# Kernel tuning notes

Hardware: AMD Instinct MI355X
Metric: run time of the kernel (lower is better)

The kernel has to match this reference:

```python
import math
import jax, jax.numpy as jnp
from jax import lax

D_MODEL = 1024
BATCH = 8
SEQ = 2048
DEPTH = 4
DEC_BATCH = 128
DEC_SEQ = 1
PAST_LEN = 16384

N_MIXERS = 3
LAYER_MIXER = tuple(i % N_MIXERS for i in range(DEPTH))
N_RET_LAYERS = LAYER_MIXER.count(0)
N_SSD_LAYERS = LAYER_MIXER.count(1)
N_HG_LAYERS = LAYER_MIXER.count(2)
EPS = 1e-6

RET_HEADS = D_MODEL // 256
RET_QK_DIM = D_MODEL // RET_HEADS
RET_V_DIM = 2 * RET_QK_DIM
RET_CHUNK = 128
ROPE_BASE = 10000.0

SSD_D_INNER = 2 * D_MODEL
SSD_HEAD_DIM = 64
SSD_HEADS = SSD_D_INNER // SSD_HEAD_DIM
SSD_GROUPS = 4
SSD_STATE = 128
SSD_CONV = 4
SSD_CONV_DIM = SSD_D_INNER + 2 * SSD_GROUPS * SSD_STATE
SSD_CHUNK = 128
DT_MIN = 0.001
DT_MAX = 0.1

HG_KEY_DIM = 128
HG_HEADS = D_MODEL // HG_KEY_DIM
HG_VAL_DIM = D_MODEL // HG_HEADS
HG_CHUNK = 64

D_FF = -(-8 * D_MODEL // (3 * 256)) * 256


def _rmsnorm(x, w=None):
    y = x * lax.rsqrt(jnp.mean(x * x, axis=-1, keepdims=True) + EPS)
    return y if w is None else y * w


def _rotary(x, pos):
    half = x.shape[-1] // 2
    inv = 1.0 / (ROPE_BASE ** (jnp.arange(half, dtype=jnp.float32) / half))
    ang = pos.astype(jnp.float32)[:, None] * inv[None, :]
    cos = jnp.cos(ang)[None, :, None, :]
    sin = jnp.sin(ang)[None, :, None, :]
    x1, x2 = x[..., :half], x[..., half:]
    return jnp.concatenate([x1 * cos - x2 * sin, x2 * cos + x1 * sin], axis=-1)


def _chunk_recurrence(q, k, v, log_a, h0, chunk):
    B, L = q.shape[0], q.shape[1]
    c = min(chunk, L)
    n = -(-L // c)
    pad = n * c - L

    def prep(t):
        t = t.astype(jnp.float32)
        if pad:
            t = jnp.pad(t, [(0, 0), (0, pad)] + [(0, 0)] * (t.ndim - 2))
        return jnp.moveaxis(t.reshape((B, n, c) + t.shape[2:]), 1, 0)

    qs, ks, vs, las = prep(q), prep(k), prep(v), prep(log_a)
    mask = jnp.tril(jnp.ones((c, c), dtype=bool))
    per_channel = log_a.ndim == 4

    def step(S, blk):
        qc, kc, vc, ac = blk
        cum = jnp.cumsum(ac, axis=1)
        tot = cum[:, -1]
        seg = cum[:, :, None] - cum[:, None]
        if per_channel:
            dec = jnp.exp(jnp.where(mask[None, :, :, None, None], seg, -jnp.inf))
            scores = jnp.einsum('bihk,bjhk,bijhk->bijh', qc, kc, dec)
            q_in = qc * jnp.exp(cum)
            k_out = kc * jnp.exp(tot[:, None] - cum)
            s_dec = jnp.exp(tot)[..., None]
        else:
            dec = jnp.exp(jnp.where(mask[None, :, :, None], seg, -jnp.inf))
            scores = jnp.einsum('bihk,bjhk->bijh', qc, kc) * dec
            q_in = qc * jnp.exp(cum)[..., None]
            k_out = kc * jnp.exp(tot[:, None] - cum)[..., None]
            s_dec = jnp.exp(tot)[..., None, None]
        o = jnp.einsum('bijh,bjhv->bihv', scores, vc) + jnp.einsum('bihk,bhkv->bihv', q_in, S)
        S = S * s_dec + jnp.einsum('bjhk,bjhv->bhkv', k_out, vc)
        return S, o

    S, o = lax.scan(step, h0.astype(jnp.float32), (qs, ks, vs, las))
    o = jnp.moveaxis(o, 0, 1).reshape((B, n * c) + o.shape[3:])[:, :L]
    return o, S


def _retention(h, pos, state, w_in, w_out):
    B, L, _ = h.shape
    qk = RET_HEADS * RET_QK_DIM
    vd = RET_HEADS * RET_V_DIM
    q, k, v, g = jnp.split(h @ w_in, [qk, 2 * qk, 2 * qk + vd], axis=-1)
    q = _rotary(q.reshape(B, L, RET_HEADS, RET_QK_DIM), pos)
    k = _rotary(k.reshape(B, L, RET_HEADS, RET_QK_DIM), pos) * (RET_QK_DIM ** -0.5)
    v = v.reshape(B, L, RET_HEADS, RET_V_DIM)
    log_gamma = jnp.log1p(-jnp.exp2(-5.0 - jnp.arange(RET_HEADS, dtype=jnp.float32)))
    log_a = jnp.broadcast_to(log_gamma, (B, L, RET_HEADS))
    o, new_state = _chunk_recurrence(q, k, v, log_a, state, RET_CHUNK)
    o = _rmsnorm(o).reshape(B, L, vd)
    return (jax.nn.silu(g) * o) @ w_out, new_state


def _ssd(h, state, conv_buf, w_in, conv_w, conv_b, dt_bias, a_log, d_skip, norm_w, w_out):
    B, L, _ = h.shape
    z, xbc, dt = jnp.split(h @ w_in, [SSD_D_INNER, SSD_D_INNER + SSD_CONV_DIM], axis=-1)
    xpad = jnp.concatenate([conv_buf.astype(jnp.float32), xbc], axis=1)
    conv = conv_b + sum(xpad[:, w:w + L] * conv_w[w] for w in range(SSD_CONV))
    new_buf = xpad[:, L:]
    xbc = jax.nn.silu(conv)
    gn = SSD_GROUPS * SSD_STATE
    xs, bm, cm = jnp.split(xbc, [SSD_D_INNER, SSD_D_INNER + gn], axis=-1)
    dt = jax.nn.softplus(dt + dt_bias)
    a = -jnp.exp(a_log.astype(jnp.float32))
    xs = xs.reshape(B, L, SSD_HEADS, SSD_HEAD_DIM)
    rep = SSD_HEADS // SSD_GROUPS
    bm = jnp.repeat(bm.reshape(B, L, SSD_GROUPS, SSD_STATE), rep, axis=2)
    cm = jnp.repeat(cm.reshape(B, L, SSD_GROUPS, SSD_STATE), rep, axis=2)
    y, new_state = _chunk_recurrence(cm, bm, xs * dt[..., None], dt * a, state, SSD_CHUNK)
    y = y + d_skip[:, None] * xs
    y = y.reshape(B, L, SSD_D_INNER) * jax.nn.silu(z)
    y = _rmsnorm(y.reshape(B, L, SSD_GROUPS, SSD_D_INNER // SSD_GROUPS)).reshape(B, L, SSD_D_INNER) * norm_w
    return y @ w_out, new_state, new_buf


def _hgrn2(h, state, lb, w_in, norm_w, w_out):
    B, L, _ = h.shape
    kd = HG_HEADS * HG_KEY_DIM
    vd = HG_HEADS * HG_VAL_DIM
    q, f, i, g = jnp.split(h @ w_in, [kd, 2 * kd, 2 * kd + vd], axis=-1)
    q = jax.nn.silu(q).reshape(B, L, HG_HEADS, HG_KEY_DIM) * (HG_KEY_DIM ** -0.5)
    f = lb + (1.0 - lb) * jax.nn.sigmoid(f)
    k = (1.0 - f).reshape(B, L, HG_HEADS, HG_KEY_DIM)
    log_a = jnp.log(f).reshape(B, L, HG_HEADS, HG_KEY_DIM)
    v = i.reshape(B, L, HG_HEADS, HG_VAL_DIM)
    o, new_state = _chunk_recurrence(q, k, v, log_a, state, HG_CHUNK)
    o = _rmsnorm(o, norm_w).reshape(B, L, vd) * jax.nn.silu(g)
    return o @ w_out, new_state


def _swiglu(h, w_in, w_out):
    gate, up = jnp.split(h @ w_in, 2, axis=-1)
    return (jax.nn.silu(gate) * up) @ w_out


def _trunk(x, c, pos0, h_ret, h_ssd, conv_buf, h_hg, p):
    B, L, _ = x.shape
    x = x.astype(jnp.float32)
    pos = pos0 + jnp.arange(L, dtype=jnp.int32)
    c_act = jax.nn.silu(c.astype(jnp.float32))
    lb = jnp.cumsum(jax.nn.softmax(p['hg_lb_logits'].astype(jnp.float32), axis=0), axis=0)
    lb = lb - lb[:1]
    new_ret, new_ssd, new_conv, new_hg = [], [], [], []
    for layer in range(DEPTH):
        mod = c_act @ p['w_ada'][layer] + p['b_ada'][layer]
        sh_m, sc_m, g_m, sh_f, sc_f, g_f = [m[:, None, :] for m in jnp.split(mod, 6, axis=-1)]
        h = _rmsnorm(x, p['norm_mix_pre'][layer]) * (1.0 + sc_m) + sh_m
        kind = LAYER_MIXER[layer]
        j = LAYER_MIXER[:layer].count(kind)
        if kind == 0:
            out, s = _retention(h, pos, h_ret[j], p['ret_w_in'][j], p['ret_w_out'][j])
            new_ret.append(s)
        elif kind == 1:
            out, s, buf = _ssd(h, h_ssd[j], conv_buf[j], p['ssd_w_in'][j], p['ssd_conv_w'][j],
                               p['ssd_conv_b'][j], p['ssd_dt_bias'][j], p['ssd_a_log'][j],
                               p['ssd_d'][j], p['ssd_norm'][j], p['ssd_w_out'][j])
            new_ssd.append(s)
            new_conv.append(buf)
        else:
            out, s = _hgrn2(h, h_hg[j], lb[layer], p['hg_w_in'][j], p['hg_norm'][j], p['hg_w_out'][j])
            new_hg.append(s)
        x = x + g_m * _rmsnorm(out, p['norm_mix_post'][layer])
        h = _rmsnorm(x, p['norm_ffn_pre'][layer]) * (1.0 + sc_f) + sh_f
        x = x + g_f * _rmsnorm(_swiglu(h, p['ffn_w_in'][layer], p['ffn_w_out'][layer]), p['norm_ffn_post'][layer])
    return x, jnp.stack(new_ret), jnp.stack(new_ssd), jnp.stack(new_conv), jnp.stack(new_hg)


def setup_inputs(seed: int = 0) -> dict:
    key = jax.random.key(seed)
    keys = iter(jax.random.split(key, 32))

    def nrm(shape, scale):
        return scale * jax.random.normal(next(keys), shape, jnp.float32)

    def gain(shape):
        return 1.0 + nrm(shape, 0.05)

    D = D_MODEL
    ret_in = 2 * RET_HEADS * RET_QK_DIM + 2 * RET_HEADS * RET_V_DIM
    ssd_in = 2 * SSD_D_INNER + 2 * SSD_GROUPS * SSD_STATE + SSD_HEADS
    hg_in = 2 * HG_HEADS * HG_KEY_DIM + 2 * HG_HEADS * HG_VAL_DIM
    dt = jnp.exp(jax.random.uniform(next(keys), (N_SSD_LAYERS, SSD_HEADS), jnp.float32,
                                    math.log(DT_MIN), math.log(DT_MAX)))
    a_log = jnp.log(jax.random.uniform(next(keys), (N_SSD_LAYERS, SSD_HEADS), jnp.float32, 1.0, 16.0))
    return {
        'x_prompt': nrm((BATCH, SEQ, D), 1.0),
        'x_sample': nrm((DEC_BATCH, DEC_SEQ, D), 1.0),
        'c_prompt': nrm((BATCH, D), 1.0),
        'c_sample': nrm((DEC_BATCH, D), 1.0),
        'state_ret': nrm((N_RET_LAYERS, DEC_BATCH, RET_HEADS, RET_QK_DIM, RET_V_DIM), 0.1),
        'state_ssd': nrm((N_SSD_LAYERS, DEC_BATCH, SSD_HEADS, SSD_STATE, SSD_HEAD_DIM), 0.1),
        'state_conv': nrm((N_SSD_LAYERS, DEC_BATCH, SSD_CONV - 1, SSD_CONV_DIM), 1.0),
        'state_hgrn': nrm((N_HG_LAYERS, DEC_BATCH, HG_HEADS, HG_KEY_DIM, HG_VAL_DIM), 0.3),
        'w_ada': nrm((DEPTH, D, 6 * D), 0.5 * D ** -0.5),
        'b_ada': nrm((DEPTH, 6 * D), 0.1),
        'norm_mix_pre': gain((DEPTH, D)),
        'norm_mix_post': gain((DEPTH, D)),
        'norm_ffn_pre': gain((DEPTH, D)),
        'norm_ffn_post': gain((DEPTH, D)),
        'ret_w_in': nrm((N_RET_LAYERS, D, ret_in), D ** -0.5),
        'ret_w_out': nrm((N_RET_LAYERS, RET_HEADS * RET_V_DIM, D), (RET_HEADS * RET_V_DIM) ** -0.5),
        'ssd_w_in': nrm((N_SSD_LAYERS, D, ssd_in), D ** -0.5),
        'ssd_conv_w': nrm((N_SSD_LAYERS, SSD_CONV, SSD_CONV_DIM), SSD_CONV ** -0.5),
        'ssd_conv_b': nrm((N_SSD_LAYERS, SSD_CONV_DIM), 0.02),
        'ssd_dt_bias': dt + jnp.log(-jnp.expm1(-dt)),
        'ssd_a_log': a_log,
        'ssd_d': gain((N_SSD_LAYERS, SSD_HEADS)),
        'ssd_norm': gain((N_SSD_LAYERS, SSD_D_INNER)),
        'ssd_w_out': nrm((N_SSD_LAYERS, SSD_D_INNER, D), SSD_D_INNER ** -0.5),
        'hg_w_in': nrm((N_HG_LAYERS, D, hg_in), D ** -0.5),
        'hg_lb_logits': nrm((DEPTH, HG_HEADS * HG_KEY_DIM), 1.0),
# ... rest of the reference not shown
```

## Files before the change

### kernel.hip

```cpp
#include <hip/hip_runtime.h>
#include <cstdio>
#include <cstdint>
namespace pg8 {
#define PG8_LAS __attribute__((address_space(3)))
typedef unsigned short bf16_t;
typedef short bf16x8 __attribute__((ext_vector_type(8)));
typedef float f32x4 __attribute__((ext_vector_type(4)));
typedef unsigned u32x4 __attribute__((ext_vector_type(4)));
constexpr int BM = 256, BK = 64, HALF = 128, HTB = HALF * BK * 2  , STAGE_BYTES = 8 * HTB, NXCD = 8, WGM = 8;

__host__ __device__ __forceinline__ int lds_byte(int r, int c) { const int st = (r >> 4) * 2 + (c >> 5), rr = r & 15, cc = c & 31, ob = rr * 64 + cc * 2; return st * 1024 + (ob ^ (((ob >> 9) & 1) << 5)); }
__host__ __device__ __forceinline__ void stage_rc(int b, int& R, int& C) { const int st = b / 1024, sb = b % 1024, swz = sb ^ (((sb >> 9) & 1) << 5); R = (st >> 1) * 16 + swz / 64; C = (st & 1) * 32 + (swz % 64) / 2; }
__host__ __device__ __forceinline__ int perm32(int rho) { const int n = rho >> 4, i = rho & 15; return 8 * (i >> 2) + 4 * n + (i & 3); }

struct Unit { int pm, pn; };
struct Gemm { const bf16_t* A; const bf16_t* Bt; int M, N, K; };

struct StaticOrder {
    int nM, nN, nwg, G, c;
    __host__ __device__ void init(int M, int N, int G_, int c_) { nM = M / BM; nN = N / BM; nwg = nM * nN; G = G_; c = c_; }
    __host__ __device__ bool next(int i, Unit& u) const {
        const long L = (long)i * G + c; if (L >= nwg) return false;
        int wgid = (int)L; { const int q = nwg / NXCD, r = nwg % NXCD, xcd = wgid % NXCD, off = wgid / NXCD; wgid = (xcd < r ? xcd * (q + 1) : r * (q + 1) + (xcd - r) * q) + off; }
        const int nig = WGM * nN, gid = wgid / nig, fm = gid * WGM, gsz = (nM - fm) < WGM ? (nM - fm) : WGM;
// ... 150 lines not shown
constexpr size_t WS_WSSDIN = WS_WRETOUT + 8 * MiB;
constexpr size_t WS_WSSDOUT = WS_WSSDIN + 11 * MiB;
constexpr size_t WS_WHGIN = WS_WSSDOUT + 4 * MiB;
constexpr size_t WS_WHGOUT = WS_WHGIN + 8 * MiB;
constexpr size_t WS_WFFNIN = WS_WHGOUT + 2 * MiB;
constexpr size_t WS_WFFNOUT = WS_WFFNIN + 44 * MiB;
constexpr size_t WS_MOD = WS_WFFNOUT + 22 * MiB;
constexpr size_t WS_CACT = WS_MOD + 24 * MiB;
constexpr size_t WS_LB = WS_CACT + 512 * 1024;
constexpr size_t WS_H = WS_CACT + 1 * MiB;
constexpr size_t WS_PROJ = WS_H + 33 * MiB;
constexpr size_t WS_RO = WS_PROJ + 200 * MiB;
constexpr size_t WS_GO = WS_RO + 65 * MiB;
constexpr size_t WS_OUT = WS_GO + 65 * MiB;
constexpr size_t WS_ACT = WS_OUT + 33 * MiB;
constexpr size_t WS_END = WS_ACT + 89 * MiB;
constexpr size_t PJ_RET_Q = 0, PJ_RET_K = PJ_RET_Q + (size_t)MT * 1024 * 2, PJ_RET_V = PJ_RET_K + (size_t)MT * 1024 * 2, PJ_RET_SG = PJ_RET_V + (size_t)MT * 2048 * 2;
constexpr size_t PJ_SSD_SZ = 0, PJ_SSD_XBC = PJ_SSD_SZ + (size_t)MT * 2048 * 2, PJ_SSD_DT = PJ_SSD_XBC + (size_t)MT * 3072 * 2;
constexpr size_t PJ_HG_Q = 0, PJ_HG_LA = PJ_HG_Q + (size_t)MT * 1024 * 2, PJ_HG_V = PJ_HG_LA + (size_t)MT * 1024 * 4, PJ_HG_SG = PJ_HG_V + (size_t)MT * 1024 * 2;
static_assert(PJ_RET_SG + (size_t)MT * 2048 * 2 <= 200 * MiB && PJ_SSD_DT + (size_t)MT * 32 * 4 <= 200 * MiB && PJ_HG_SG + (size_t)MT * 1024 * 2 <= 200 * MiB, "proj map");
constexpr int CW_BAR = 4096;

constexpr size_t O_Y = 0;
constexpr size_t O_RETP = (size_t)MT * D;
constexpr size_t O_RETS = O_RETP + (size_t)2 * 8 * 4 * 256 * 512;
constexpr size_t O_SSDP = O_RETS + (size_t)2 * 128 * 4 * 256 * 512;
constexpr size_t O_SSDS = O_SSDP + (size_t)8 * 32 * 128 * 64;
constexpr size_t O_CONVP = O_SSDS + (size_t)128 * 32 * 128 * 64;
constexpr size_t O_CONVS = O_CONVP + (size_t)8 * 3 * 3072;
constexpr size_t O_HGP = O_CONVS + (size_t)128 * 3 * 3072;
constexpr size_t O_HGS = O_HGP + (size_t)8 * 8 * 128 * 128;
// ... 256 lines not shown
    }
    __syncthreads();
}
static_assert(8 * 128 * 128 <= SCR_BYTES, "skinny reduction buffer");

__device__ __forceinline__ int cond_of_row(int row) { return row < MPR ? (row >> 11) : (BP + row - MPR); }
struct RnParams { f32x4 gwp[4], a[4], sh[4]; };
template <int MODE>
__device__ __forceinline__ void rn_load_params(RnParams& P, const float* modr, const float* wpost, int goff, const float* wpre, int shoff, int scoff, int lane) {
#pragma unroll
    for (int j = 0; j < 4; ++j) { const int c = 4 * lane + 256 * j;
        if (MODE != 0) P.gwp[j] = *(const GAS f32x4*)(modr + goff + c) * *(const GAS f32x4*)(wpost + c);
        if (MODE != 2) { P.a[j] = *(const GAS f32x4*)(wpre + c) * (*(const GAS f32x4*)(modr + scoff + c) + 1.f); P.sh[j] = *(const GAS f32x4*)(modr + shoff + c); } }
}
template <int MODE>
__device__ __forceinline__ void rn_row(const RnParams& P, f32x4 (&x)[4], const v2u (&yw)[4], float* Xrow, bf16* Hrow, int lane) {
    if (MODE != 0) {
        f32x4 y[4]; float ss = 0.f;
#pragma unroll
        for (int j = 0; j < 4; ++j) { y[j] = (f32x4){bflo(yw[j].x), bfhi(yw[j].x), bflo(yw[j].y), bfhi(yw[j].y)}; ss += (y[j][0] * y[j][0] + y[j][1] * y[j][1]) + (y[j][2] * y[j][2] + y[j][3] * y[j][3]); }
        const float r1 = rsqrtf(wave_sum(ss) * (1.f / D) + EPS);
#pragma unroll
        for (int j = 0; j < 4; ++j) x[j] = x[j] + P.gwp[j] * (y[j] * r1);
    }
#pragma unroll
    for (int j = 0; j < 4; ++j) *(GAS f32x4*)(Xrow + 4 * lane + 256 * j) = x[j];
    if (MODE != 2) {
        float s2 = 0.f;
#pragma unroll
        for (int j = 0; j < 4; ++j) s2 += (x[j][0] * x[j][0] + x[j][1] * x[j][1]) + (x[j][2] * x[j][2] + x[j][3] * x[j][3]);
        const float r2 = rsqrtf(wave_sum(s2) * (1.f / D) + EPS);
#pragma unroll
        for (int j = 0; j < 4; ++j) *(GAS v2u*)(Hrow + 4 * lane + 256 * j) = pack4v((x[j] * r2) * P.a[j] + P.sh[j]);
    }
}
template <int MODE>
__device__ __forceinline__ void resnorm_phase(Frame& F, const float* xp, const float* xs, float* X, const bf16* Y, bf16* H, const float* MOD,
                                              const float* wpost, int goff, const float* wpre, int shoff, int scoff) {
    const int gw = F.vcu * NWAVES + F.wave, NGW = F.G * NWAVES, lane = F.lane;
    const int per = (MPR + NGW - 1) / NGW;
    RnParams P;
    for (int r0 = gw * per; r0 < MPR; r0 += NGW * per) {
        const int r1 = (r0 + per < MPR) ? r0 + per : MPR;
        int cond = r0 >> 11;
        rn_load_params<MODE>(P, MOD + (size_t)cond * NMODALL, wpost, goff, wpre, shoff, scoff, lane);
        f32x4 xn[4]; v2u yn[4];
        const float* src = (MODE == 0) ? xp : X;
#pragma unroll
        for (int j = 0; j < 4; ++j) { xn[j] = *(const GAS f32x4*)(src + (size_t)r0 * D + 4 * lane + 256 * j); yn[j] = (v2u){0u, 0u}; if (MODE != 0) yn[j] = *(const GAS v2u*)(Y + (size_t)r0 * D + 4 * lane + 256 * j); }
        for (int row = r0; row < r1; ++row) {
            f32x4 x[4]; v2u yw[4];
#pragma unroll
            for (int j = 0; j < 4; ++j) { x[j] = xn[j]; yw[j] = yn[j]; }
            if ((row >> 11) != cond) { cond = row >> 11; rn_load_params<MODE>(P, MOD + (size_t)cond * NMODALL, wpost, goff, wpre, shoff, scoff, lane); }
            if (row + 1 < r1) {
#pragma unroll
                for (int j = 0; j < 4; ++j) { xn[j] = *(const GAS f32x4*)(src + (size_t)(row + 1) * D + 4 * lane + 256 * j); if (MODE != 0) yn[j] = *(const GAS v2u*)(Y + (size_t)(row + 1) * D + 4 * lane + 256 * j); } }
            rn_row<MODE>(P, x, yw, X + (size_t)row * D, H + (size_t)row * D, lane);
        }
    }
    for (int row = MPR + gw; row < MT; row += NGW) {
        rn_load_params<MODE>(P, MOD + (size_t)cond_of_row(row) * NMODALL, wpost, goff, wpre, shoff, scoff, lane);
        f32x4 x[4]; v2u yw[4];
        const float* src = (MODE == 0) ? xs + (size_t)(row - MPR) * D : X + (size_t)row * D;
#pragma unroll
        for (int j = 0; j < 4; ++j) { x[j] = *(const GAS f32x4*)(src + 4 * lane + 256 * j); yw[j] = (v2u){0u, 0u}; if (MODE != 0) yw[j] = *(const GAS v2u*)(Y + (size_t)row * D + 4 * lane + 256 * j); }
        rn_row<MODE>(P, x, yw, X + (size_t)row * D, H + (size_t)row * D, lane);
    }
}
template <int MIX>
__device__ __forceinline__ void gatenorm_phase(Frame& F, const bf16* RO, const bf16* GATE, bf16* GO, const float* nw) {
    const int gw = F.vcu * NWAVES + F.wave, NGW = F.G * NWAVES, lane = F.lane;
    constexpr int W = (MIX == 2) ? 1024 : 2048, NJ = W / 512;
    const int per = (MPR + NGW - 1) / NGW;
    float wv[NJ][8];
#pragma unroll
    for (int j = 0; j < NJ; ++j)
#pragma unroll
        for (int e = 0; e < 8; ++e) { const int c = 8 * lane + 512 * j + e; wv[j][e] = (MIX == 1) ? nw[c] : ((MIX == 2) ? nw[c & 127] : 1.f); }
#pragma unroll 1
    for (int seg = 0; seg < 2; ++seg) {
        const int r0 = seg == 0 ? gw * per : MPR + gw;
// ... 47 lines not shown
__device__ __forceinline__ void rec_step(LAS unsigned char* lds, const int w, const int lane, f32x4 (&S)[Cf::KPW][Cf::VS / 16], const LAS float* cum, const OutFn& out, const int tok0) {
    constexpr int C = Cf::C, KD = Cf::KD, VS = Cf::VS, NIT = C / 16, NJT = C / 16, NVT = VS / 16, KSK = KD / 32, KSC = C / 32;
    constexpr int RSK = Cf::RSK, RSV = Cf::RSV, RSP = Cf::RSP;
    constexpr bool CH = Cf::CH;
    const int fr = lane & 15, fq = lane >> 4, q4 = fr >> 2, p4 = fr & 3;
    const unsigned lbase = (unsigned)(size_t)lds;
    constexpr int NP = NIT * NJT, PPW = (NP + 7) / 8, NO = NVT * NIT, OPW = (NO + 7) / 8;
    static_assert((NIT == 4 && NVT == 4) || (NP <= 8 && NO <= 8), "tile deal");
    constexpr bool SHQ = (NIT == 4) && !CH;
    const int it = (NIT == 4) ? (w & 3) : (w / NJT);
    f32x4 O[OPW];
    if constexpr (SHQ) {
        f32x4 p[2] = {(f32x4){0.f, 0.f, 0.f, 0.f}, (f32x4){0.f, 0.f, 0.f, 0.f}};
        f32x4 o2[2] = {(f32x4){0.f, 0.f, 0.f, 0.f}, (f32x4){0.f, 0.f, 0.f, 0.f}};
        const int j0 = w >> 2;
#pragma unroll
        for (int ks = 0; ks < KSK; ++ks) {
            const bf16x8 qf = *(const LAS bf16x8*)(lds + Cf::QA + (16 * it + fr) * RSK + (32 * ks + 8 * fq) * 2);
#pragma unroll
            for (int tt = 0; tt < 2; ++tt) { const int jt = j0 + 2 * tt;
                if (jt <= it) { const bf16x8 a = *(const LAS bf16x8*)(lds + Cf::KA + (16 * jt + fr) * RSK + (32 * ks + 8 * fq) * 2); p[tt] = MFMA16(a, qf, p[tt]); }
                const bf16x8 s = *(const LAS bf16x8*)(lds + Cf::ST + (16 * jt + fr) * RSK + (32 * ks + 8 * fq) * 2); o2[tt] = MFMA16(s, qf, o2[tt]); }
        }
        const int i = 16 * it + fr; const float ci = cum[i], ei = __expf(ci);
#pragma unroll
        for (int tt = 0; tt < 2; ++tt) { const int jt = j0 + 2 * tt;
#pragma unroll
            for (int r = 0; r < 4; ++r) { const int j = 16 * jt + 4 * fq + r; const float e = __expf(fminf(ci - cum[j], 0.f)); p[tt][r] = (j <= i) ? p[tt][r] * e : 0.f; }
            *(LAS v2u*)(lds + Cf::PM + (16 * it + fr) * RSP + (16 * jt + 4 * fq) * 2) = pack4v(p[tt]);
            O[tt] = o2[tt] * ei; }
    } else {
// ... 24 lines not shown
                for (int ks = 0; ks < KSK; ++ks) {
                    const bf16x8 a = *(const LAS bf16x8*)(lds + Cf::ST + (16 * vt + fr) * RSK + (32 * ks + 8 * fq) * 2);
                    const bf16x8 b = *(const LAS bf16x8*)(lds + Cf::QB + (16 * it3 + fr) * RSK + (32 * ks + 8 * fq) * 2);
                    o = MFMA16(a, b, o); }
                if (!CH) o = o * __expf(cum[16 * it3 + fr]);
                O[tt] = o; } }
    }
#pragma unroll
    for (int ki = 0; ki < Cf::KPW; ++ki) { const int kt = w + 8 * ki;
        if (!CH) { const float d = __expf(cum[C - 1]);
#pragma unroll
            for (int vt = 0; vt < NVT; ++vt) S[ki][vt] = S[ki][vt] * d; }
        else { const LAS float* ds = (const LAS float*)(lds + Cf::DS) + 16 * kt + 4 * fq; const f32x4 d = (f32x4){ds[0], ds[1], ds[2], ds[3]};
#pragma unroll
            for (int vt = 0; vt < NVT; ++vt) S[ki][vt] = S[ki][vt] * d; } }
    {
        s16x4 vl[KSC][NVT], vh[KSC][NVT], kl[KSC][Cf::KPW], kh[KSC][Cf::KPW];
#pragma unroll
        for (int ks = 0; ks < KSC; ++ks) {
#pragma unroll
            for (int vt = 0; vt < NVT; ++vt) { const unsigned ad = lbase + Cf::VB + (32 * ks + 8 * fq + q4) * RSV + (16 * vt + 4 * p4) * 2; TRRD(vl[ks][vt], ad, 0); TRRD(vh[ks][vt], ad, 4 * RSV); }
#pragma unroll
            for (int ki = 0; ki < Cf::KPW; ++ki) { const unsigned ad = lbase + Cf::KB + (32 * ks + 8 * fq + q4) * RSK + (16 * (w + 8 * ki) + 4 * p4) * 2; TRRD(kl[ks][ki], ad, 0); TRRD(kh[ks][ki], ad, 4 * RSK); } }
        TR_WAIT();
#pragma unroll
        for (int ks = 0; ks < KSC; ++ks)
#pragma unroll
            for (int ki = 0; ki < Cf::KPW; ++ki) { const bf16x8 a = TR_JOIN(kl[ks][ki], kh[ks][ki]);
#pragma unroll
                for (int vt = 0; vt < NVT; ++vt) S[ki][vt] = MFMA16(a, TR_JOIN(vl[ks][vt], vh[ks][vt]), S[ki][vt]); }
    }
    LDS_BARRIER();
    if constexpr (NIT == 4) {
        const int v0 = w >> 2;
        s16x4 al[KSC][2], ah[KSC][2]; bf16x8 pb[KSC];
#pragma unroll
        for (int ks = 0; ks < KSC; ++ks) {
#pragma unroll
            for (int tt = 0; tt < 2; ++tt) { const unsigned ad = lbase + Cf::V + (32 * ks + 8 * fq + q4) * RSV + (16 * (v0 + 2 * tt) + 4 * p4) * 2; TRRD(al[ks][tt], ad, 0); TRRD(ah[ks][tt], ad, 4 * RSV); } }
#pragma unroll
        for (int ks = 0; ks < KSC; ++ks) pb[ks] = *(const LAS bf16x8*)(lds + Cf::PM + (16 * it + fr) * RSP + (32 * ks + 8 * fq) * 2);
        TR_WAIT();
#pragma unroll
        for (int ks = 0; ks < KSC; ++ks) { O[0] = MFMA16(TR_JOIN(al[ks][0], ah[ks][0]), pb[ks], O[0]); O[1] = MFMA16(TR_JOIN(al[ks][1], ah[ks][1]), pb[ks], O[1]); }
        out(tok0 + 16 * it + fr, 16 * it + fr, 16 * v0 + 4 * fq, O[0]);
// ... 25 lines not shown
template <class Cf> __device__ __forceinline__ void rec_store_state(Frame& F, const f32x4 (&S)[Cf::KPW][Cf::VS / 16], float* dst, int ldv) {
    const int fr = F.lane & 15, fq = F.lane >> 4;
#pragma unroll
    for (int ki = 0; ki < Cf::KPW; ++ki) { const int kt = F.wave + 8 * ki;
#pragma unroll
        for (int vt = 0; vt < Cf::VS / 16; ++vt)
#pragma unroll
            for (int r = 0; r < 4; ++r) dst[(size_t)(16 * kt + 4 * fq + r) * ldv + 16 * vt + fr] = S[ki][vt][r]; }
}

struct CfRet { static constexpr int C = 64, KD = 256, VS = 64, KPW = 2, RSK = 528, RSV = 144, RSP = 144; static constexpr bool CH = false;
    static constexpr int QA = 0, KA = 33792, QB = QA, KB = KA, V = 67584, VB = 76800, PM = 86016, ST = 95232, CUM = 129024, DS = 0, END = 129280; };
static_assert(CfRet::END <= SCR_BYTES, "ret lds");
struct RetOut { bf16* dst;
    __device__ __forceinline__ void operator()(int tok, int i, int vv0, const f32x4 o) const { *(GAS v2u*)(dst + (size_t)tok * 2048 + vv0) = pack4v(o); } };
__device__ __forceinline__ void ret_prompt_item(Frame& F, int item, const bf16* Q, const bf16* K, const bf16* V, bf16* RO, float* st_out) {
    const int b = item >> 5, h = (item >> 3) & 3, vs = item & 7, tid = F.tid;
    const float lg = logf(1.f - exp2f(-5.f - (float)h));
    LAS float* cum = (LAS float*)(F.lds + CfRet::CUM);
    __syncthreads();
    if (tid < 64) cum[tid] = (float)(tid + 1) * lg;
    f32x4 S[CfRet::KPW][4];
    rec_zero_state<CfRet>(F, S);
    const bf16* qg = Q + (size_t)(b * SEQ) * 1024 + h * 256; const bf16* kg = K + (size_t)(b * SEQ) * 1024 + h * 256; const bf16* vg = V + (size_t)(b * SEQ) * 2048 + h * 512 + vs * 64;
    const RetOut out{RO + (size_t)(b * SEQ) * 2048 + h * 512 + vs * 64};
    v4u qr[4], kr[4], vr;
#pragma unroll
    for (int i = 0; i < 4; ++i) { const int pc = tid + 512 * i, row = pc >> 5, c16 = pc & 31; qr[i] = *(const GAS v4u*)(qg + (size_t)row * 1024 + c16 * 8); kr[i] = *(const GAS v4u*)(kg + (size_t)row * 1024 + c16 * 8); }
    vr = *(const GAS v4u*)(vg + (size_t)(tid >> 3) * 2048 + (tid & 7) * 8);
    const float vsc = __expf((float)(63 - (tid >> 3)) * lg);
    for (int c = 0; c < SEQ / 64; ++c) {
#pragma unroll
        for (int i = 0; i < 4; ++i) { const int pc = tid + 512 * i, row = pc >> 5, c16 = pc & 31;
            *(LAS v4u*)(F.lds + CfRet::QA + row * 528 + c16 * 16) = qr[i]; *(LAS v4u*)(F.lds + CfRet::KA + row * 528 + c16 * 16) = kr[i]; }
        { const int row = tid >> 3, c16 = tid & 7; *(LAS v4u*)(F.lds + CfRet::V + row * 144 + c16 * 16) = vr;
          float f[8]; unpack8(vr, f);
#pragma unroll
          for (int e = 0; e < 8; ++e) f[e] *= vsc;
          *(LAS v4u*)(F.lds + CfRet::VB + row * 144 + c16 * 16) = pack8(f); }
        if (c + 1 < SEQ / 64) { const size_t r0 = (size_t)(c + 1) * 64;
#pragma unroll
            for (int i = 0; i < 4; ++i) { const int pc = tid + 512 * i, row = pc >> 5, c16 = pc & 31; qr[i] = *(const GAS v4u*)(qg + (r0 + row) * 1024 + c16 * 8); kr[i] = *(const GAS v4u*)(kg + (r0 + row) * 1024 + c16 * 8); }
            vr = *(const GAS v4u*)(vg + (r0 + (tid >> 3)) * 2048 + (tid & 7) * 8); }
        LDS_BARRIER();
        rec_step<CfRet>(F.lds, F.wave, F.lane, S, cum, out, c * 64);
    }
    rec_store_state<CfRet>(F, S, st_out + ((size_t)(b * 4 + h) * 256) * 512 + vs * 64, 512);
}
__device__ __forceinline__ void ret_sample_items(Frame& F, const bf16* Q, const bf16* K, const bf16* V, bf16* RO, const float* st_in, float* st_out) {
    LAS float* qk = (LAS float*)F.lds; LAS float* red = qk + 512;
    const int tid = F.tid, lane = F.lane, w = F.wave;
    for (int item = F.vcu; item < MS * 4; item += F.G) {
        const int bs = item >> 2, h = item & 3; const size_t row = MPR + bs;
        __syncthreads();
        qk[tid] = tid < 256 ? bf2f(Q[row * 1024 + h * 256 + tid]) : bf2f(K[row * 1024 + h * 256 + (tid - 256)]);
        float v[8]; unpack8(*(const GAS v4u*)(V + row * 2048 + h * 512 + 8 * lane), v);
        __syncthreads();
        const float g = 1.f - exp2f(-5.f - (float)h);
        const float* sin = st_in + ((size_t)(bs * 4 + h) * 256) * 512 + 8 * lane; float* sout = st_out + ((size_t)(bs * 4 + h) * 256) * 512 + 8 * lane;
        float o[8];
#pragma unroll
        for (int e = 0; e < 8; ++e) o[e] = 0.f;
#pragma unroll 8
// ... 258 lines not shown
    F.lds = (LAS unsigned char*)lds_raw;
    F.tid = threadIdx.x; F.lane = F.tid & 63; F.wave = __builtin_amdgcn_readfirstlane(F.tid >> 6);
    F.G = gridDim.x; { const int bx = blockIdx.x; F.vcu = (F.G % 8 == 0) ? (bx % 8) * (F.G / 8) + bx / 8 : bx; }
    unsigned char* ws = args.ws;
    gu32* ctl = (gu32*)(ws + WS_CTL);
    for (int u = F.tid; u < (LDS_BYTES - LDSCTL_OFF) / 4; u += NWAVES * 64) ((LAS unsigned*)(F.lds + LDSCTL_OFF))[u] = 0u;
    __syncthreads();
    XcdBarrier bar; bar.bar = (unsigned*)(ctl + CW_BAR); bar.x = 0; bar.st = nullptr;
    if (MK_N_LAUNCHES == 1) bar = xcd_barrier_post((unsigned*)(ctl + CW_BAR), (volatile LAS unsigned*)(F.lds + LDSCTL_OFF) + 8);
    const int lo = args.ph_lo, hi = args.ph_hi;
#define IN(k) (lo <= (k) && (k) < hi)
#define SEAM(k) do { if (IN((k) + 1)) xcd_barrier(bar); } while (0)
#define INP(i) (args.in[i])
    float* const out = args.out;
    float* const X = out + O_Y;
    bf16* const Hb = (bf16*)(ws + WS_H); bf16* const RO = (bf16*)(ws + WS_RO); bf16* const GO = (bf16*)(ws + WS_GO); bf16* const OUTB = (bf16*)(ws + WS_OUT); bf16* const ACT = (bf16*)(ws + WS_ACT);
    float* const MOD = (float*)(ws + WS_MOD); float* const LB = (float*)(ws + WS_LB);
    bf16* const CACT = (bf16*)(ws + WS_CACT);
    bf16* const WADA = (bf16*)(ws + WS_WADA);
    unsigned char* const PJ = ws + WS_PROJ;

    if (IN(0)) { REPEAT(REP_P0) {
        int itb = 0;
#pragma unroll 1
        for (int l = 0; l < 4; ++l) p0_matrix(F, INP(I_WADA) + (size_t)l * D * NMOD, D, NMOD, WADA + (size_t)l * NMOD * D, false, itb);
#pragma unroll 1
        for (int j = 0; j < 2; ++j) p0_matrix(F, INP(I_RETIN) + (size_t)j * D * RET_IN, D, RET_IN, (bf16*)(ws + WS_WRETIN) + (size_t)j * RET_IN * D, false, itb);
#pragma unroll 1
        for (int j = 0; j < 2; ++j) p0_matrix(F, INP(I_RETOUT) + (size_t)j * 2048 * D, 2048, D, (bf16*)(ws + WS_WRETOUT) + (size_t)j * D * 2048, false, itb);
        p0_matrix(F, INP(I_SSDIN), D, SSD_IN, (bf16*)(ws + WS_WSSDIN), false, itb);
// ... 8 lines not shown
            if (row < NCOND) { const float* src = row < BP ? INP(I_CP) + (size_t)row * D : INP(I_CS) + (size_t)(row - BP) * D;
                const f32x4 a = *(const GAS f32x4*)(src + c8), b = *(const GAS f32x4*)(src + c8 + 4); o = pack8v(silu4(a), silu4(b)); }
            *(GAS v4u*)(CACT + (size_t)row * D + c8) = o; }
        for (int idx = F.vcu * 512 + F.tid; idx < 1024; idx += F.G * 512) { const float* lg = INP(I_HGLB);
            const float l0 = lg[idx], l1 = lg[1024 + idx], l2 = lg[2048 + idx], l3 = lg[3072 + idx], m = fmaxf(fmaxf(l0, l1), fmaxf(l2, l3));
            const float e0 = expf(l0 - m), e1 = expf(l1 - m), e2 = expf(l2 - m), e3 = expf(l3 - m); LB[idx] = (e1 + e2) / ((e0 + e1) + (e2 + e3)); }
        }
        SEAM(0);
    }
    if (IN(1)) {
        const EmitMod E{MOD, INP(I_BADA)};
        REPEAT(REP_SKINNY) skinny_gemm<8>(F, CACT, D, 2, NCOND, 0, WADA, (NMODALL / 256) * 8, false, E, 0, F.G);
        SEAM(1);
    }
    if (IN(2)) {
        resnorm_phase<0>(F, INP(I_XP), INP(I_XS), X, nullptr, Hb, MOD, nullptr, 0, INP(I_NMPRE), 0 * NMOD + 0 * D, 0 * NMOD + 1 * D);
        SEAM(2);
    }

#define MAIN_GEMM(EmitT, eobj, Aptr, Btptr, N_, K_) do { pg8::Gemm g_{(const pg8::bf16_t*)(Aptr), (const pg8::bf16_t*)(Btptr), MPR, (N_), (K_)}; pg8::StaticOrder S_; S_.init(MPR, (N_), F.G, (int)blockIdx.x); \
        const EpiGen<EmitT> E_{eobj}; _Pragma("unroll") for (int rg_ = 0; rg_ < REP_GEMM; ++rg_) pg8::gemm_phase<EpiGen<EmitT>, pg8::StaticOrder, PG8_ALIGN, PG8_SP2>(F.lds, g_, S_, E_); } while (0)
#define FFN_BLOCK(L, pb, LASTL) do { \
    if (IN((pb) + 4)) { resnorm_phase<1>(F, nullptr, nullptr, X, OUTB, Hb, MOD, INP(I_NMPOST) + (L) * D, (L) * NMOD + 2 * D, INP(I_NFPRE) + (L) * D, (L) * NMOD + 3 * D, (L) * NMOD + 4 * D); SEAM((pb) + 4); } \
    if (IN((pb) + 5)) { const bf16* wt_ = (const bf16*)(ws + WS_WFFNIN) + (size_t)(L) * FFN_IN * D; const EmitFfnIn e_{ACT}; \
        MAIN_GEMM(EmitFfnIn, e_, Hb, wt_, FFN_IN, D); REPEAT(REP_SKINNY) skinny_gemm<8>(F, Hb + (size_t)MPR * D, D, 1, MS, MPR, wt_, (FFN_IN / 256) * 8, false, e_, F.G / 2, F.G / 2); SEAM((pb) + 5); } \
    if (IN((pb) + 6)) { const bf16* wt_ = (const bf16*)(ws + WS_WFFNOUT) + (size_t)(L) * D * DFF; const EmitOut e_{OUTB}; \
        MAIN_GEMM(EmitOut, e_, ACT, wt_, D, DFF); REPEAT(REP_SKINNY) skinny_gemm<4>(F, ACT + (size_t)MPR * DFF, DFF, 2, MS, MPR, wt_, (D / 256) * 8, false, e_, 0, F.G); SEAM((pb) + 6); } \
    if (IN((pb) + 7)) { if (LASTL) resnorm_phase<2>(F, nullptr, nullptr, X, OUTB, Hb, MOD, INP(I_NFPOST) + (L) * D, (L) * NMOD + 5 * D, nullptr, 0, 0); \
        else resnorm_phase<1>(F, nullptr, nullptr, X, OUTB, Hb, MOD, INP(I_NFPOST) + (L) * D, (L) * NMOD + 5 * D, INP(I_NMPRE) + ((L) + 1) * D, ((L) + 1) * NMOD + 0 * D, ((L) + 1) * NMOD + 1 * D); \
        if (!(LASTL)) SEAM((pb) + 7); } } while (0)
#define OUT_PROJ(pb, wt, K_) do { if (IN((pb) + 3)) { const EmitOut e_{OUTB}; MAIN_GEMM(EmitOut, e_, GO, (wt), D, (K_)); REPEAT(REP_SKINNY) skinny_gemm<4>(F, GO + (size_t)MPR * (K_), (K_), 2, MS, MPR, (wt), (D / 256) * 8, false, e_, 0, F.G); SEAM((pb) + 3); } } while (0)
#define RET_LAYER(L, J, pb) do { \
    bf16* const Qp_ = (bf16*)(PJ + PJ_RET_Q); bf16* const Kp_ = (bf16*)(PJ + PJ_RET_K); bf16* const Vp_ = (bf16*)(PJ + PJ_RET_V); bf16* const SGp_ = (bf16*)(PJ + PJ_RET_SG); \
    if (IN((pb) + 0)) { const bf16* wt_ = (const bf16*)(ws + WS_WRETIN) + (size_t)(J) * RET_IN * D; const EmitRetIn e_{Qp_, Kp_, Vp_, SGp_}; \
        MAIN_GEMM(EmitRetIn, e_, Hb, wt_, RET_IN, D); REPEAT(REP_SKINNY) skinny_gemm<8>(F, Hb + (size_t)MPR * D, D, 1, MS, MPR, wt_, (RET_IN / 256) * 8, false, e_, 0, F.G); SEAM((pb) + 0); } \
    if (IN((pb) + 1)) { REPEAT(REP_PROMPT) for (int item = F.vcu; item < 256; item += F.G) ret_prompt_item(F, item, Qp_, Kp_, Vp_, RO, out + O_RETP + (size_t)(J) * 8 * 4 * 256 * 512); \
        REPEAT(REP_SAMPLE) ret_sample_items(F, Qp_, Kp_, Vp_, RO, INP(I_SRET) + (size_t)(J) * 128 * 4 * 256 * 512, out + O_RETS + (size_t)(J) * 128 * 4 * 256 * 512); SEAM((pb) + 1); } \
    if (IN((pb) + 2)) { REPEAT(REP_GN) gatenorm_phase<0>(F, RO, SGp_, GO, nullptr); SEAM((pb) + 2); } \
    OUT_PROJ(pb, (const bf16*)(ws + WS_WRETOUT) + (size_t)(J) * D * 2048, 2048); \
    } while (0)

    RET_LAYER(0, 0, 3);
    FFN_BLOCK(0, 3, false);
    {
        constexpr int pb = 11;
        bf16* const SZ_ = (bf16*)(PJ + PJ_SSD_SZ); bf16* const XBC_ = (bf16*)(PJ + PJ_SSD_XBC); float* const DT_ = (float*)(PJ + PJ_SSD_DT);
        if (IN(pb + 0)) { const bf16* wt_ = (const bf16*)(ws + WS_WSSDIN); const EmitSsdIn e_{SZ_, XBC_}; const EmitDt ed_{DT_};
            MAIN_GEMM(EmitSsdIn, e_, Hb, wt_, SSD_INM, D);
            REPEAT(REP_SKINNY) skinny_gemm<8>(F, Hb + (size_t)MPR * D, D, 1, MS, MPR, wt_, (SSD_INM / 256) * 8, false, e_, 0, F.G);
            REPEAT(REP_SKINNY) skinny_gemm<8>(F, Hb, D, MT / 128, MT, 0, wt_, 1, true, ed_, 100, 129);
            SEAM(pb + 0); }
        if (IN(pb + 1)) {
// ... 53 lines not shown
```

Measured before the change: 3.702 ms.

## Fuse retention sample-state update into prompt scan, store residual as bf16

When the grid has 256 workgroups, each workgroup's retention prompt item now also streams its two sample retention states, decaying and updating them chunk by chunk with nontemporal loads and stores. This overlaps the memory-bound sample-state update with the compute-bound prompt scan instead of running it as a separate pass. Separately, the residual stream between resnorm phases is kept in a bf16 workspace buffer, and fp32 is written only at the final layer, which halves residual traffic but loses precision in the accumulated residual. Two inner loops are also reshaped to cut register pressure: one unroll is reduced and the K/V transpose loads are moved inside the per-k-step loop.

After: 3.537 ms. 4.5% less time.

```diff
diff --git a/kernel.hip b/kernel.hip
--- a/kernel.hip
+++ b/kernel.hip
@@ -188,7 +188,8 @@
 constexpr size_t WS_GO = WS_RO + 65 * MiB;
 constexpr size_t WS_OUT = WS_GO + 65 * MiB;
 constexpr size_t WS_ACT = WS_OUT + 33 * MiB;
-constexpr size_t WS_END = WS_ACT + 89 * MiB;
+constexpr size_t WS_XB = WS_ACT + 89 * MiB;
+constexpr size_t WS_END = WS_XB + 33 * MiB;
 constexpr size_t PJ_RET_Q = 0, PJ_RET_K = PJ_RET_Q + (size_t)MT * 1024 * 2, PJ_RET_V = PJ_RET_K + (size_t)MT * 1024 * 2, PJ_RET_SG = PJ_RET_V + (size_t)MT * 2048 * 2;
 constexpr size_t PJ_SSD_SZ = 0, PJ_SSD_XBC = PJ_SSD_SZ + (size_t)MT * 2048 * 2, PJ_SSD_DT = PJ_SSD_XBC + (size_t)MT * 3072 * 2;
 constexpr size_t PJ_HG_Q = 0, PJ_HG_LA = PJ_HG_Q + (size_t)MT * 1024 * 2, PJ_HG_V = PJ_HG_LA + (size_t)MT * 1024 * 4, PJ_HG_SG = PJ_HG_V + (size_t)MT * 1024 * 2;
@@ -475,7 +476,7 @@
         if (MODE != 2) { P.a[j] = *(const GAS f32x4*)(wpre + c) * (*(const GAS f32x4*)(modr + scoff + c) + 1.f); P.sh[j] = *(const GAS f32x4*)(modr + shoff + c); } }
 }
 template <int MODE>
-__device__ __forceinline__ void rn_row(const RnParams& P, f32x4 (&x)[4], const v2u (&yw)[4], float* Xrow, bf16* Hrow, int lane) {
+__device__ __forceinline__ void rn_row(const RnParams& P, f32x4 (&x)[4], const v2u (&yw)[4], bf16* Xbrow, float* Xfrow, bf16* Hrow, int lane) {
     if (MODE != 0) {
         f32x4 y[4]; float ss = 0.f;
 #pragma unroll
@@ -485,7 +486,7 @@
         for (int j = 0; j < 4; ++j) x[j] = x[j] + P.gwp[j] * (y[j] * r1);
     }
 #pragma unroll
-    for (int j = 0; j < 4; ++j) *(GAS f32x4*)(Xrow + 4 * lane + 256 * j) = x[j];
+    for (int j = 0; j < 4; ++j) { if (MODE == 2) *(GAS f32x4*)(Xfrow + 4 * lane + 256 * j) = x[j]; else *(GAS v2u*)(Xbrow + 4 * lane + 256 * j) = pack4v(x[j]); }
     if (MODE != 2) {
         float s2 = 0.f;
 #pragma unroll
@@ -495,8 +496,9 @@
         for (int j = 0; j < 4; ++j) *(GAS v2u*)(Hrow + 4 * lane + 256 * j) = pack4v((x[j] * r2) * P.a[j] + P.sh[j]);
     }
 }
+__device__ __forceinline__ f32x4 ld_x4(const bf16* p) { const v2u w = *(const GAS v2u*)p; return (f32x4){bflo(w.x), bfhi(w.x), bflo(w.y), bfhi(w.y)}; }
 template <int MODE>
-__device__ __forceinline__ void resnorm_phase(Frame& F, const float* xp, const float* xs, float* X, const bf16* Y, bf16* H, const float* MOD,
+__device__ __forceinline__ void resnorm_phase(Frame& F, const float* xp, const float* xs, bf16* Xb, float* Xf, const bf16* Y, bf16* H, const float* MOD,
                                               const float* wpost, int goff, const float* wpre, int shoff, int scoff) {
     const int gw = F.vcu * NWAVES + F.wave, NGW = F.G * NWAVES, lane = F.lane;
     const int per = (MPR + NGW - 1) / NGW;
@@ -506,9 +508,8 @@
         int cond = r0 >> 11;
         rn_load_params<MODE>(P, MOD + (size_t)cond * NMODALL, wpost, goff, wpre, shoff, scoff, lane);
         f32x4 xn[4]; v2u yn[4];
-        const float* src = (MODE == 0) ? xp : X;
-#pragma unroll
-        for (int j = 0; j < 4; ++j) { xn[j] = *(const GAS f32x4*)(src + (size_t)r0 * D + 4 * lane + 256 * j); yn[j] = (v2u){0u, 0u}; if (MODE != 0) yn[j] = *(const GAS v2u*)(Y + (size_t)r0 * D + 4 * lane + 256 * j); }
+#pragma unroll
+        for (int j = 0; j < 4; ++j) { const size_t o_ = (size_t)r0 * D + 4 * lane + 256 * j; xn[j] = (MODE == 0) ? *(const GAS f32x4*)(xp + o_) : ld_x4(Xb + o_); yn[j] = (v2u){0u, 0u}; if (MODE != 0) yn[j] = *(const GAS v2u*)(Y + o_); }
         for (int row = r0; row < r1; ++row) {
             f32x4 x[4]; v2u yw[4];
 #pragma unroll
@@ -516,17 +517,16 @@
             if ((row >> 11) != cond) { cond = row >> 11; rn_load_params<MODE>(P, MOD + (size_t)cond * NMODALL, wpost, goff, wpre, shoff, scoff, lane); }
             if (row + 1 < r1) {
 #pragma unroll
-                for (int j = 0; j < 4; ++j) { xn[j] = *(const GAS f32x4*)(src + (size_t)(row + 1) * D + 4 * lane + 256 * j); if (MODE != 0) yn[j] = *(const GAS v2u*)(Y + (size_t)(row + 1) * D + 4 * lane + 256 * j); } }
-            rn_row<MODE>(P, x, yw, X + (size_t)row * D, H + (size_t)row * D, lane);
+                for (int j = 0; j < 4; ++j) { const size_t o_ = (size_t)(row + 1) * D + 4 * lane + 256 * j; xn[j] = (MODE == 0) ? *(const GAS f32x4*)(xp + o_) : ld_x4(Xb + o_); if (MODE != 0) yn[j] = *(const GAS v2u*)(Y + o_); } }
+            rn_row<MODE>(P, x, yw, Xb + (size_t)row * D, Xf + (size_t)row * D, H + (size_t)row * D, lane);
         }
     }
     for (int row = MPR + gw; row < MT; row += NGW) {
         rn_load_params<MODE>(P, MOD + (size_t)cond_of_row(row) * NMODALL, wpost, goff, wpre, shoff, scoff, lane);
         f32x4 x[4]; v2u yw[4];
-        const float* src = (MODE == 0) ? xs + (size_t)(row - MPR) * D : X + (size_t)row * D;
-#pragma unroll
-        for (int j = 0; j < 4; ++j) { x[j] = *(const GAS f32x4*)(src + 4 * lane + 256 * j); yw[j] = (v2u){0u, 0u}; if (MODE != 0) yw[j] = *(const GAS v2u*)(Y + (size_t)row * D + 4 * lane + 256 * j); }
-        rn_row<MODE>(P, x, yw, X + (size_t)row * D, H + (size_t)row * D, lane);
+#pragma unroll
+        for (int j = 0; j < 4; ++j) { const int c_ = 4 * lane + 256 * j; x[j] = (MODE == 0) ? *(const GAS f32x4*)(xs + (size_t)(row - MPR) * D + c_) : ld_x4(Xb + (size_t)row * D + c_); yw[j] = (v2u){0u, 0u}; if (MODE != 0) yw[j] = *(const GAS v2u*)(Y + (size_t)row * D + c_); }
+        rn_row<MODE>(P, x, yw, Xb + (size_t)row * D, Xf + (size_t)row * D, H + (size_t)row * D, lane);
     }
 }
 template <int MIX>
@@ -604,7 +604,7 @@
         f32x4 p[2] = {(f32x4){0.f, 0.f, 0.f, 0.f}, (f32x4){0.f, 0.f, 0.f, 0.f}};
         f32x4 o2[2] = {(f32x4){0.f, 0.f, 0.f, 0.f}, (f32x4){0.f, 0.f, 0.f, 0.f}};
         const int j0 = w >> 2;
-#pragma unroll
+#pragma unroll 4
         for (int ks = 0; ks < KSK; ++ks) {
             const bf16x8 qf = *(const LAS bf16x8*)(lds + Cf::QA + (16 * it + fr) * RSK + (32 * ks + 8 * fq) * 2);
 #pragma unroll
@@ -659,21 +659,18 @@
         else { const LAS float* ds = (const LAS float*)(lds + Cf::DS) + 16 * kt + 4 * fq; const f32x4 d = (f32x4){ds[0], ds[1], ds[2], ds[3]};
 #pragma unroll
             for (int vt = 0; vt < NVT; ++vt) S[ki][vt] = S[ki][vt] * d; } }
-    {
-        s16x4 vl[KSC][NVT], vh[KSC][NVT], kl[KSC][Cf::KPW], kh[KSC][Cf::KPW];
-#pragma unroll
-        for (int ks = 0; ks < KSC; ++ks) {
-#pragma unroll
-            for (int vt = 0; vt < NVT; ++vt) { const unsigned ad = lbase + Cf::VB + (32 * ks + 8 * fq + q4) * RSV + (16 * vt + 4 * p4) * 2; TRRD(vl[ks][vt], ad, 0); TRRD(vh[ks][vt], ad, 4 * RSV); }
-#pragma unroll
-            for (int ki = 0; ki < Cf::KPW; ++ki) { const unsigned ad = lbase + Cf::KB + (32 * ks + 8 * fq + q4) * RSK + (16 * (w + 8 * ki) + 4 * p4) * 2; TRRD(kl[ks][ki], ad, 0); TRRD(kh[ks][ki], ad, 4 * RSK); } }
+#pragma unroll
+    for (int ks = 0; ks < KSC; ++ks) {
+        s16x4 vl[NVT], vh[NVT], kl[Cf::KPW], kh[Cf::KPW];
+#pragma unroll
+        for (int vt = 0; vt < NVT; ++vt) { const unsigned ad = lbase + Cf::VB + (32 * ks + 8 * fq + q4) * RSV + (16 * vt + 4 * p4) * 2; TRRD(vl[vt], ad, 0); TRRD(vh[vt], ad, 4 * RSV); }
+#pragma unroll
+        for (int ki = 0; ki < Cf::KPW; ++ki) { const unsigned ad = lbase + Cf::KB + (32 * ks + 8 * fq + q4) * RSK + (16 * (w + 8 * ki) + 4 * p4) * 2; TRRD(kl[ki], ad, 0); TRRD(kh[ki], ad, 4 * RSK); }
         TR_WAIT();
 #pragma unroll
-        for (int ks = 0; ks < KSC; ++ks)
-#pragma unroll
-            for (int ki = 0; ki < Cf::KPW; ++ki) { const bf16x8 a = TR_JOIN(kl[ks][ki], kh[ks][ki]);
-#pragma unroll
-                for (int vt = 0; vt < NVT; ++vt) S[ki][vt] = MFMA16(a, TR_JOIN(vl[ks][vt], vh[ks][vt]), S[ki][vt]); }
+        for (int ki = 0; ki < Cf::KPW; ++ki) { const bf16x8 a = TR_JOIN(kl[ki], kh[ki]);
+#pragma unroll
+            for (int vt = 0; vt < NVT; ++vt) S[ki][vt] = MFMA16(a, TR_JOIN(vl[vt], vh[vt]), S[ki][vt]); }
     }
     LDS_BARRIER();
     if constexpr (NIT == 4) {
@@ -729,10 +726,14 @@
 static_assert(CfRet::END <= SCR_BYTES, "ret lds");
 struct RetOut { bf16* dst;
     __device__ __forceinline__ void operator()(int tok, int i, int vv0, const f32x4 o) const { *(GAS v2u*)(dst + (size_t)tok * 2048 + vv0) = pack4v(o); } };
-__device__ __forceinline__ void ret_prompt_item(Frame& F, int item, const bf16* Q, const bf16* K, const bf16* V, bf16* RO, float* st_out) {
+template <bool fuse>
+__device__ __forceinline__ void ret_prompt_item(Frame& F, int item, const bf16* Q, const bf16* K, const bf16* V, bf16* RO, float* st_out,
+                                                const float* sst_in, float* sst_out) {
     const int b = item >> 5, h = (item >> 3) & 3, vs = item & 7, tid = F.tid;
     const float lg = logf(1.f - exp2f(-5.f - (float)h));
     LAS float* cum = (LAS float*)(F.lds + CfRet::CUM);
+    LAS float* sqk = (LAS float*)(F.lds + CfRet::END);
+    LAS float* sred = sqk + 1024;
     __syncthreads();
     if (tid < 64) cum[tid] = (float)(tid + 1) * lg;
     f32x4 S[CfRet::KPW][4];
@@ -744,7 +745,17 @@
     for (int i = 0; i < 4; ++i) { const int pc = tid + 512 * i, row = pc >> 5, c16 = pc & 31; qr[i] = *(const GAS v4u*)(qg + (size_t)row * 1024 + c16 * 8); kr[i] = *(const GAS v4u*)(kg + (size_t)row * 1024 + c16 * 8); }
     vr = *(const GAS v4u*)(vg + (size_t)(tid >> 3) * 2048 + (tid & 7) * 8);
     const float vsc = __expf((float)(63 - (tid >> 3)) * lg);
+    const int sc4 = (tid & 127) * 4, srq = tid >> 7;
+    f32x4 sv = (f32x4){0.f, 0.f, 0.f, 0.f}, so = sv, sst[4]; float sg = 0.f; const float* sin = sst_in; float* sout = sst_out; size_t srow = 0; int shh = 0;
+#define RET_S_SETUP(si) do { const int sit_ = F.vcu + 256 * (si), bs_ = sit_ >> 2; shh = sit_ & 3; srow = MPR + bs_; \
+        sqk[(si) * 512 + tid] = tid < 256 ? bf2f(Q[srow * 1024 + shh * 256 + tid]) : bf2f(K[srow * 1024 + shh * 256 + (tid - 256)]); \
+        const v2u vw_ = *(const GAS v2u*)(V + srow * 2048 + shh * 512 + sc4); sv = (f32x4){bflo(vw_.x), bfhi(vw_.x), bflo(vw_.y), bfhi(vw_.y)}; \
+        so = (f32x4){0.f, 0.f, 0.f, 0.f}; sg = 1.f - exp2f(-5.f - (float)shh); \
+        sin = sst_in + ((size_t)(bs_ * 4 + shh) * 256) * 512 + sc4; sout = sst_out + ((size_t)(bs_ * 4 + shh) * 256) * 512 + sc4; } while (0)
+#define RET_S_LOAD(st_) do { _Pragma("unroll") for (int k_ = 0; k_ < 4; ++k_) sst[k_] = __builtin_nontemporal_load((const GAS f32x4*)(sin + (size_t)(16 * (st_) + srq + 4 * k_) * 512)); } while (0)
+    if (fuse) { RET_S_SETUP(0); RET_S_LOAD(0); }
     for (int c = 0; c < SEQ / 64; ++c) {
+        const int sidx = c >> 4, sstep = c & 15;
 #pragma unroll
         for (int i = 0; i < 4; ++i) { const int pc = tid + 512 * i, row = pc >> 5, c16 = pc & 31;
             *(LAS v4u*)(F.lds + CfRet::QA + row * 528 + c16 * 16) = qr[i]; *(LAS v4u*)(F.lds + CfRet::KA + row * 528 + c16 * 16) = kr[i]; }
@@ -759,9 +770,27 @@
             vr = *(const GAS v4u*)(vg + (r0 + (tid >> 3)) * 2048 + (tid & 7) * 8); }
         LDS_BARRIER();
         rec_step<CfRet>(F.lds, F.wave, F.lane, S, cum, out, c * 64);
-    }
+        if (fuse) {
+#pragma unroll
+            for (int k = 0; k < 4; ++k) { const int rr = 16 * sstep + srq + 4 * k; const float kf = sqk[sidx * 512 + 256 + rr], qf = sqk[sidx * 512 + rr];
+                const f32x4 s = sst[k] * sg + sv * kf;
+                __builtin_nontemporal_store(s, (GAS f32x4*)(sout + (size_t)rr * 512)); so = so + s * qf; }
+            if (sstep == 0 && sidx == 1) {
+                const float acc = (sred[tid] + sred[512 + tid]) + (sred[1024 + tid] + sred[1536 + tid]);
+                const int sit0 = F.vcu, bs0 = sit0 >> 2, h0 = sit0 & 3;
+                RO[(size_t)(MPR + bs0) * 2048 + h0 * 512 + tid] = (bf16)(cvt_pk_bf16(acc, acc) & 0xffffu); }
+            if (sstep == 15) { *(LAS f32x4*)(sred + srq * 512 + sc4) = so; if (sidx == 0) RET_S_SETUP(1); }
+            if (c + 1 < SEQ / 64) RET_S_LOAD((c + 1) & 15);
+        }
+    }
+#undef RET_S_SETUP
+#undef RET_S_LOAD
+    if (fuse) { __syncthreads();
+        const float acc = (sred[tid] + sred[512 + tid]) + (sred[1024 + tid] + sred[1536 + tid]);
+        RO[srow * 2048 + shh * 512 + tid] = (bf16)(cvt_pk_bf16(acc, acc) & 0xffffu); }
     rec_store_state<CfRet>(F, S, st_out + ((size_t)(b * 4 + h) * 256) * 512 + vs * 64, 512);
 }
+static_assert(CfRet::END + 4096 + 8192 <= SCR_BYTES, "ret lds + sample stream");
 __device__ __forceinline__ void ret_sample_items(Frame& F, const bf16* Q, const bf16* K, const bf16* V, bf16* RO, const float* st_in, float* st_out) {
     LAS float* qk = (LAS float*)F.lds; LAS float* red = qk + 512;
     const int tid = F.tid, lane = F.lane, w = F.wave;
@@ -1050,6 +1079,7 @@
 #define INP(i) (args.in[i])
     float* const out = args.out;
     float* const X = out + O_Y;
+    bf16* const XB = (bf16*)(ws + WS_XB);
     bf16* const Hb = (bf16*)(ws + WS_H); bf16* const RO = (bf16*)(ws + WS_RO); bf16* const GO = (bf16*)(ws + WS_GO); bf16* const OUTB = (bf16*)(ws + WS_OUT); bf16* const ACT = (bf16*)(ws + WS_ACT);
     float* const MOD = (float*)(ws + WS_MOD); float* const LB = (float*)(ws + WS_LB);
     bf16* const CACT = (bf16*)(ws + WS_CACT);
@@ -1088,28 +1118,30 @@
         SEAM(1);
     }
     if (IN(2)) {
-        resnorm_phase<0>(F, INP(I_XP), INP(I_XS), X, nullptr, Hb, MOD, nullptr, 0, INP(I_NMPRE), 0 * NMOD + 0 * D, 0 * NMOD + 1 * D);
+        resnorm_phase<0>(F, INP(I_XP), INP(I_XS), XB, X, nullptr, Hb, MOD, nullptr, 0, INP(I_NMPRE), 0 * NMOD + 0 * D, 0 * NMOD + 1 * D);
         SEAM(2);
     }
 
 #define MAIN_GEMM(EmitT, eobj, Aptr, Btptr, N_, K_) do { pg8::Gemm g_{(const pg8::bf16_t*)(Aptr), (const pg8::bf16_t*)(Btptr), MPR, (N_), (K_)}; pg8::StaticOrder S_; S_.init(MPR, (N_), F.G, (int)blockIdx.x); \
         const EpiGen<EmitT> E_{eobj}; _Pragma("unroll") for (int rg_ = 0; rg_ < REP_GEMM; ++rg_) pg8::gemm_phase<EpiGen<EmitT>, pg8::StaticOrder, PG8_ALIGN, PG8_SP2>(F.lds, g_, S_, E_); } while (0)
 #define FFN_BLOCK(L, pb, LASTL) do { \
-    if (IN((pb) + 4)) { resnorm_phase<1>(F, nullptr, nullptr, X, OUTB, Hb, MOD, INP(I_NMPOST) + (L) * D, (L) * NMOD + 2 * D, INP(I_NFPRE) + (L) * D, (L) * NMOD + 3 * D, (L) * NMOD + 4 * D); SEAM((pb) + 4); } \
+    if (IN((pb) + 4)) { resnorm_phase<1>(F, nullptr, nullptr, XB, X, OUTB, Hb, MOD, INP(I_NMPOST) + (L) * D, (L) * NMOD + 2 * D, INP(I_NFPRE) + (L) * D, (L) * NMOD + 3 * D, (L) * NMOD + 4 * D); SEAM((pb) + 4); } \
     if (IN((pb) + 5)) { const bf16* wt_ = (const bf16*)(ws + WS_WFFNIN) + (size_t)(L) * FFN_IN * D; const EmitFfnIn e_{ACT}; \
         MAIN_GEMM(EmitFfnIn, e_, Hb, wt_, FFN_IN, D); REPEAT(REP_SKINNY) skinny_gemm<8>(F, Hb + (size_t)MPR * D, D, 1, MS, MPR, wt_, (FFN_IN / 256) * 8, false, e_, F.G / 2, F.G / 2); SEAM((pb) + 5); } \
     if (IN((pb) + 6)) { const bf16* wt_ = (const bf16*)(ws + WS_WFFNOUT) + (size_t)(L) * D * DFF; const EmitOut e_{OUTB}; \
         MAIN_GEMM(EmitOut, e_, ACT, wt_, D, DFF); REPEAT(REP_SKINNY) skinny_gemm<4>(F, ACT + (size_t)MPR * DFF, DFF, 2, MS, MPR, wt_, (D / 256) * 8, false, e_, 0, F.G); SEAM((pb) + 6); } \
-    if (IN((pb) + 7)) { if (LASTL) resnorm_phase<2>(F, nullptr, nullptr, X, OUTB, Hb, MOD, INP(I_NFPOST) + (L) * D, (L) * NMOD + 5 * D, nullptr, 0, 0); \
-        else resnorm_phase<1>(F, nullptr, nullptr, X, OUTB, Hb, MOD, INP(I_NFPOST) + (L) * D, (L) * NMOD + 5 * D, INP(I_NMPRE) + ((L) + 1) * D, ((L) + 1) * NMOD + 0 * D, ((L) + 1) * NMOD + 1 * D); \
+    if (IN((pb) + 7)) { if (LASTL) resnorm_phase<2>(F, nullptr, nullptr, XB, X, OUTB, Hb, MOD, INP(I_NFPOST) + (L) * D, (L) * NMOD + 5 * D, nullptr, 0, 0); \
+        else resnorm_phase<1>(F, nullptr, nullptr, XB, X, OUTB, Hb, MOD, INP(I_NFPOST) + (L) * D, (L) * NMOD + 5 * D, INP(I_NMPRE) + ((L) + 1) * D, ((L) + 1) * NMOD + 0 * D, ((L) + 1) * NMOD + 1 * D); \
         if (!(LASTL)) SEAM((pb) + 7); } } while (0)
 #define OUT_PROJ(pb, wt, K_) do { if (IN((pb) + 3)) { const EmitOut e_{OUTB}; MAIN_GEMM(EmitOut, e_, GO, (wt), D, (K_)); REPEAT(REP_SKINNY) skinny_gemm<4>(F, GO + (size_t)MPR * (K_), (K_), 2, MS, MPR, (wt), (D / 256) * 8, false, e_, 0, F.G); SEAM((pb) + 3); } } while (0)
 #define RET_LAYER(L, J, pb) do { \
     bf16* const Qp_ = (bf16*)(PJ + PJ_RET_Q); bf16* const Kp_ = (bf16*)(PJ + PJ_RET_K); bf16* const Vp_ = (bf16*)(PJ + PJ_RET_V); bf16* const SGp_ = (bf16*)(PJ + PJ_RET_SG); \
     if (IN((pb) + 0)) { const bf16* wt_ = (const bf16*)(ws + WS_WRETIN) + (size_t)(J) * RET_IN * D; const EmitRetIn e_{Qp_, Kp_, Vp_, SGp_}; \
         MAIN_GEMM(EmitRetIn, e_, Hb, wt_, RET_IN, D); REPEAT(REP_SKINNY) skinny_gemm<8>(F, Hb + (size_t)MPR * D, D, 1, MS, MPR, wt_, (RET_IN / 256) * 8, false, e_, 0, F.G); SEAM((pb) + 0); } \
-    if (IN((pb) + 1)) { REPEAT(REP_PROMPT) for (int item = F.vcu; item < 256; item += F.G) ret_prompt_item(F, item, Qp_, Kp_, Vp_, RO, out + O_RETP + (size_t)(J) * 8 * 4 * 256 * 512); \
-        REPEAT(REP_SAMPLE) ret_sample_items(F, Qp_, Kp_, Vp_, RO, INP(I_SRET) + (size_t)(J) * 128 * 4 * 256 * 512, out + O_RETS + (size_t)(J) * 128 * 4 * 256 * 512); SEAM((pb) + 1); } \
+    if (IN((pb) + 1)) { const bool fuse_ = (F.G == 256); const float* ssi_ = INP(I_SRET) + (size_t)(J) * 128 * 4 * 256 * 512; float* sso_ = out + O_RETS + (size_t)(J) * 128 * 4 * 256 * 512; \
+        if (fuse_) { REPEAT(REP_PROMPT) ret_prompt_item<true>(F, F.vcu, Qp_, Kp_, Vp_, RO, out + O_RETP + (size_t)(J) * 8 * 4 * 256 * 512, ssi_, sso_); } \
+        else { for (int item = F.vcu; item < 256; item += F.G) ret_prompt_item<false>(F, item, Qp_, Kp_, Vp_, RO, out + O_RETP + (size_t)(J) * 8 * 4 * 256 * 512, ssi_, sso_); \
+            REPEAT(REP_SAMPLE) ret_sample_items(F, Qp_, Kp_, Vp_, RO, ssi_, sso_); } SEAM((pb) + 1); } \
     if (IN((pb) + 2)) { REPEAT(REP_GN) gatenorm_phase<0>(F, RO, SGp_, GO, nullptr); SEAM((pb) + 2); } \
     OUT_PROJ(pb, (const bf16*)(ws + WS_WRETOUT) + (size_t)(J) * D * 2048, 2048); \
     } while (0)
```
